# Performance work log

Hardware: AMD Instinct MI355X
Metric: run time of the kernel (lower is better)

The kernel has to match this reference:

```python
"""One layer of a conditioned hybrid bidirectional encoder trunk with parallel head groups, applied to two request groups that share the same weights.

Layer (Conformer macaron with adaLN conditioning):
  x += 1/2 * g1 * SwiGLU_1(mod(rmsnorm(x), sh1, sc1))
  x += g2 * W_out[ SWA-GQA-with-sink heads || MLA heads ](mod(rmsnorm(x), sh2, sc2))
  x += 1/2 * g3 * SwiGLU_2(mod(rmsnorm(x), sh3, sc3))
  x  = rmsnorm(x)
where (sh*, sc*, g*) = Linear(silu(c)) per sequence.

Inputs:  x_prompt (BATCH, SEQ, D_MODEL), x_sample (DEC_BATCH, DEC_SEQ, D_MODEL),
         c_prompt (BATCH, D_MODEL), c_sample (DEC_BATCH, D_MODEL), weights stacked over DEPTH.
Outputs: (y_prompt (BATCH, SEQ, D_MODEL), y_sample (DEC_BATCH, DEC_SEQ, D_MODEL)).
"""
import math
import jax, jax.numpy as jnp
from jax import lax
import numpy as np

D_MODEL = 1024
BATCH = 4
SEQ = 8192
DEPTH = 1
DEC_BATCH = 8
DEC_SEQ = 4096

D_FF = 2816
N_HEADS_A = 8
N_KV_A = 2
HEAD_DIM_A = 64
GROUP_A = N_HEADS_A // N_KV_A
WINDOW = 128
BLOCK = 128
N_HEADS_B = 8
Q_LORA = 256
KV_LORA = 128
NOPE_B = 64
ROPE_B = 32
QK_DIM_B = NOPE_B + ROPE_B
V_DIM_B = 64
ROPE_THETA = 10000.0
EPS = 1e-6
A_Q = N_HEADS_A * HEAD_DIM_A
A_KV = N_KV_A * HEAD_DIM_A
IN_WIDTH = A_Q + 2 * A_KV + Q_LORA + KV_LORA + ROPE_B
MIX_WIDTH = N_HEADS_A * HEAD_DIM_A + N_HEADS_B * V_DIM_B
N_MOD = 9


def rmsnorm(x, g):
    xf = x.astype(jnp.float32)
    y = xf * lax.rsqrt(jnp.mean(xf * xf, axis=-1, keepdims=True) + EPS)
    return (y * g.astype(jnp.float32)).astype(x.dtype)


def modulate(h, shift, scale):
    return h * (1 + scale[:, None, :]) + shift[:, None, :]


def rope(x):
    S, d = x.shape[1], x.shape[-1]
    pos = jnp.arange(S, dtype=jnp.float32)
    inv = ROPE_THETA ** (-jnp.arange(0, d, 2, dtype=jnp.float32) / d)
    ang = pos[:, None] * inv[None, :]
    cos = jnp.cos(ang)[None, :, None, :]
    sin = jnp.sin(ang)[None, :, None, :]
    xf = x.astype(jnp.float32)
    x1, x2 = xf[..., : d // 2], xf[..., d // 2:]
    out = jnp.concatenate([x1 * cos - x2 * sin, x2 * cos + x1 * sin], axis=-1)
    return out.astype(x.dtype)


def swiglu(h, wg, wu, wd):
    return (jax.nn.silu(h @ wg) * (h @ wu)) @ wd


def window_attention(q, k, v, sink):
    B, S, H, d = q.shape
    nb = S // BLOCK
    qb = q.reshape(B, nb, BLOCK, N_KV_A, GROUP_A, d)
    pad = ((0, 0), (BLOCK, BLOCK), (0, 0), (0, 0))
    kp = jnp.pad(k, pad).reshape(B, nb + 2, BLOCK, N_KV_A, d)
    vp = jnp.pad(v, pad).reshape(B, nb + 2, BLOCK, N_KV_A, d)
    kw = jnp.concatenate([kp[:, :-2], kp[:, 1:-1], kp[:, 2:]], axis=2)
    vw = jnp.concatenate([vp[:, :-2], vp[:, 1:-1], vp[:, 2:]], axis=2)
    s = jnp.einsum('bnqhgd,bnjhd->bnhgqj', qb, kw).astype(jnp.float32) / math.sqrt(d)
    qi = jnp.arange(BLOCK)[:, None]
    kj = jnp.arange(3 * BLOCK)[None, :]
    band = jnp.abs(kj - BLOCK - qi) <= WINDOW
    kpos = jnp.arange(nb)[:, None] * BLOCK + jnp.arange(3 * BLOCK)[None, :] - BLOCK
    inside = (kpos >= 0) & (kpos < S)
    mask = band[None, :, :] & inside[:, None, :]
    s = jnp.where(mask[None, :, None, None, :, :], s, -1e30)
    sk = sink.astype(jnp.float32).reshape(N_KV_A, GROUP_A)[None, None, :, :, None, None]
    m = jnp.maximum(jnp.max(s, axis=-1, keepdims=True), sk)
    p = jnp.exp(s - m)
    p = p / (jnp.sum(p, axis=-1, keepdims=True) + jnp.exp(sk - m))
    o = jnp.einsum('bnhgqj,bnjhd->bnqhgd', p.astype(v.dtype), vw)
    return o.reshape(B, S, H * d)


def dense_attention(q, k, v):
    B, S, H, dq = q.shape
    nb = S // BLOCK
    qb = q.reshape(B, nb, BLOCK, H, dq).transpose(1, 0, 2, 3, 4)
    scale = 1.0 / math.sqrt(dq)

    def one(qblk):
        s = jnp.einsum('bqhd,bkhd->bhqk', qblk, k).astype(jnp.float32) * scale
        p = jax.nn.softmax(s, axis=-1)
        return jnp.einsum('bhqk,bkhd->bqhd', p.astype(v.dtype), v)

    o = lax.map(one, qb)
    return o.transpose(1, 0, 2, 3, 4).reshape(B, S, H * v.shape[-1])


def token_mixing(h, w_in, swa_q_norm, swa_k_norm, swa_sink, mla_q_lora_norm, mla_w_uq,
                 mla_kv_lora_norm, mla_w_ukv, mla_q_norm, mla_k_norm, w_out):
    B, S, _ = h.shape
    z = h @ w_in
    cuts = np.cumsum([A_Q, A_KV, A_KV, Q_LORA, KV_LORA]).tolist()
    qa, ka, va, cq, ckv, kr = jnp.split(z, cuts, axis=-1)
    qa = rope(rmsnorm(qa.reshape(B, S, N_HEADS_A, HEAD_DIM_A), swa_q_norm))
    ka = rope(rmsnorm(ka.reshape(B, S, N_KV_A, HEAD_DIM_A), swa_k_norm))
    va = va.reshape(B, S, N_KV_A, HEAD_DIM_A)
    oa = window_attention(qa, ka, va, swa_sink)
    qb = (rmsnorm(cq, mla_q_lora_norm) @ mla_w_uq).reshape(B, S, N_HEADS_B, QK_DIM_B)
    kv = (rmsnorm(ckv, mla_kv_lora_norm) @ mla_w_ukv).reshape(B, S, N_HEADS_B, NOPE_B + V_DIM_B)
    k_nope, vb = kv[..., :NOPE_B], kv[..., NOPE_B:]
    k_rope = jnp.broadcast_to(kr[:, :, None, :], (B, S, N_HEADS_B, ROPE_B))
    kb = jnp.concatenate([k_nope, k_rope], axis=-1)
    qb = rmsnorm(qb, mla_q_norm)
    kb = rmsnorm(kb, mla_k_norm)
    qb = jnp.concatenate([qb[..., :NOPE_B], rope(qb[..., NOPE_B:])], axis=-1)
    kb = jnp.concatenate([kb[..., :NOPE_B], rope(kb[..., NOPE_B:])], axis=-1)
    ob = dense_attention(qb, kb, vb)
    return jnp.concatenate([oa, ob], axis=-1) @ w_out


def setup_inputs(seed: int = 0) -> dict:
    key = jax.random.key(seed)
    ks = jax.random.split(key, 32)
    f32 = jnp.float32

    def nrm(k, shape, std):
        return jax.random.normal(k, shape, f32) * std

    def gain(k, dim):
        return 1.0 + 0.02 * jax.random.normal(k, (DEPTH, dim), f32)

    L = DEPTH
    return {
        "x_prompt": nrm(ks[0], (BATCH, SEQ, D_MODEL), 1.0),
        "x_sample": nrm(ks[1], (DEC_BATCH, DEC_SEQ, D_MODEL), 1.0),
        "c_prompt": nrm(ks[2], (BATCH, D_MODEL), 1.0),
        "c_sample": nrm(ks[3], (DEC_BATCH, D_MODEL), 1.0),
        "ada_w": nrm(ks[4], (L, D_MODEL, N_MOD * D_MODEL), D_MODEL ** -0.5),
        "ada_b": nrm(ks[5], (L, N_MOD * D_MODEL), 0.02),
        "ffn1_norm": gain(ks[6], D_MODEL),
        "ffn1_wg": nrm(ks[7], (L, D_MODEL, D_FF), D_MODEL ** -0.5),
        "ffn1_wu": nrm(ks[8], (L, D_MODEL, D_FF), D_MODEL ** -0.5),
        "ffn1_wd": nrm(ks[9], (L, D_FF, D_MODEL), D_FF ** -0.5),
        "mix_norm": gain(ks[10], D_MODEL),
        "w_in": nrm(ks[11], (L, D_MODEL, IN_WIDTH), D_MODEL ** -0.5),
        "swa_q_norm": gain(ks[12], HEAD_DIM_A),
        "swa_k_norm": gain(ks[13], HEAD_DIM_A),
        "swa_sink": nrm(ks[14], (L, N_HEADS_A), 0.5),
        "mla_q_lora_norm": gain(ks[15], Q_LORA),
        "mla_w_uq": nrm(ks[16], (L, Q_LORA, N_HEADS_B * QK_DIM_B), Q_LORA ** -0.5),
        "mla_kv_lora_norm": gain(ks[17], KV_LORA),
        "mla_w_ukv": nrm(ks[18], (L, KV_LORA, N_HEADS_B * (NOPE_B + V_DIM_B)), KV_LORA ** -0.5),
        "mla_q_norm": gain(ks[19], QK_DIM_B),
        "mla_k_norm": gain(ks[20], QK_DIM_B),
        "w_out": nrm(ks[21], (L, MIX_WIDTH, D_MODEL), MIX_WIDTH ** -0.5),
        "ffn2_norm": gain(ks[22], D_MODEL),
        "ffn2_wg": nrm(ks[23], (L, D_MODEL, D_FF), D_MODEL ** -0.5),
        "ffn2_wu": nrm(ks[24], (L, D_MODEL, D_FF), D_MODEL ** -0.5),
        "ffn2_wd": nrm(ks[25], (L, D_FF, D_MODEL), D_FF ** -0.5),
        "final_norm": gain(ks[26], D_MODEL),
    }


def reference(x_prompt, x_sample, c_prompt, c_sample, ada_w, ada_b, ffn1_norm, ffn1_wg, ffn1_wu,
              ffn1_wd, mix_norm, w_in, swa_q_norm, swa_k_norm, swa_sink, mla_q_lora_norm, mla_w_uq,
              mla_kv_lora_norm, mla_w_ukv, mla_q_norm, mla_k_norm, w_out, ffn2_norm, ffn2_wg,
              ffn2_wu, ffn2_wd, final_norm):
    def trunk(x, c):
        for l in range(DEPTH):
            mod = jax.nn.silu(c) @ ada_w[l] + ada_b[l]
            sh1, sc1, g1, sh2, sc2, g2, sh3, sc3, g3 = jnp.split(mod, N_MOD, axis=-1)
            h = modulate(rmsnorm(x, ffn1_norm[l]), sh1, sc1)
            x = x + 0.5 * g1[:, None, :] * swiglu(h, ffn1_wg[l], ffn1_wu[l], ffn1_wd[l])
            h = modulate(rmsnorm(x, mix_norm[l]), sh2, sc2)
            y = token_mixing(h, w_in[l], swa_q_norm[l], swa_k_norm[l], swa_sink[l],
                             mla_q_lora_norm[l], mla_w_uq[l], mla_kv_lora_norm[l], mla_w_ukv[l],
                             mla_q_norm[l], mla_k_norm[l], w_out[l])
            x = x + g2[:, None, :] * y
            h = modulate(rmsnorm(x, ffn2_norm[l]), sh3, sc3)
            x = x + 0.5 * g3[:, None, :] * swiglu(h, ffn2_wg[l], ffn2_wu[l], ffn2_wd[l])
            x = rmsnorm(x, final_norm[l])
        return x

    y_prompt = trunk(x_prompt, c_prompt)
    y_sample = trunk(x_sample, c_sample)
    return (y_prompt, y_sample)
```

## Files before the change

kernel.hip:

```cpp
#include <hip/hip_runtime.h>
#include <hip/hip_cooperative_groups.h>
#include <cstdio>
#include <cstdint>
namespace cg = cooperative_groups;
namespace pg8 {
#define PG8_LAS __attribute__((address_space(3)))
typedef unsigned short bf16_t;
typedef short bf16x8 __attribute__((ext_vector_type(8)));
typedef float f32x4 __attribute__((ext_vector_type(4)));
typedef unsigned u32x4 __attribute__((ext_vector_type(4)));
constexpr int BM = 256, BK = 64, HALF = 128, HTB = HALF * BK * 2  , STAGE_BYTES = 8 * HTB, NXCD = 8, WGM = 8;

__host__ __device__ __forceinline__ int lds_byte(int r, int c) { const int st = (r >> 4) * 2 + (c >> 5), rr = r & 15, cc = c & 31, ob = rr * 64 + cc * 2; return st * 1024 + (ob ^ (((ob >> 9) & 1) << 5)); }
__host__ __device__ __forceinline__ void stage_rc(int b, int& R, int& C) { const int st = b / 1024, sb = b % 1024, swz = sb ^ (((sb >> 9) & 1) << 5); R = (st >> 1) * 16 + swz / 64; C = (st & 1) * 32 + (swz % 64) / 2; }
__host__ __device__ __forceinline__ int perm32(int rho) { const int n = rho >> 4, i = rho & 15; return 8 * (i >> 2) + 4 * n + (i & 3); }
struct Unit { int pm, pn; };
struct Gemm { const bf16_t* A; const bf16_t* Bt; int M, N, K, lda; };

struct StaticOrder {
    int nM, nN, nwg, G, c;
    __host__ __device__ void init(int M, int N, int G_, int c_) { nM = M / BM; nN = N / BM; nwg = nM * nN; G = G_; c = c_; }
    __host__ __device__ bool next(int i, Unit& u) const {
        const long L = (long)i * G + c; if (L >= nwg) return false;
        int wgid = (int)L; { const int q = nwg / NXCD, r = nwg % NXCD, xcd = wgid % NXCD, off = wgid / NXCD; wgid = (xcd < r ? xcd * (q + 1) : r * (q + 1) + (xcd - r) * q) + off; }
// ... 239 lines not shown
}

struct Args { const float* in[27]; float* out; unsigned char* ws; };

__device__ __forceinline__ void transpose_item(const float* W, int K, int N, bf16_t* WT, int mode, LAS float* scr, int item, int lane) {
    const int nblk = N / 32, kb = item / nblk, nb = item % nblk, k0 = 64 * kb, n0 = 32 * nb;
    int d0 = n0;
    if (mode == 1) d0 = (n0 >> 7) * 256 + (n0 & 127);
    else if (mode == 2) d0 = (n0 >> 7) * 256 + 128 + (n0 & 127);
#pragma unroll 8
    for (int i = 0; i < 32; ++i) { const int kk = 2 * i + (lane >> 5); scr[kk * 33 + (lane & 31)] = W[(size_t)(k0 + kk) * N + n0 + (lane & 31)]; }
    asm volatile("s_waitcnt lgkmcnt(0)" ::: "memory");
    const int c = lane & 7;
#pragma unroll
    for (int j = 0; j < 4; ++j) { const int n = (lane >> 3) + 8 * j; const LAS float* s = scr + (8 * c) * 33 + n;
        u32x4 o; o.x = pk2(s[0 * 33], s[1 * 33]); o.y = pk2(s[2 * 33], s[3 * 33]); o.z = pk2(s[4 * 33], s[5 * 33]); o.w = pk2(s[6 * 33], s[7 * 33]);
        *(u32x4*)(WT + (size_t)(d0 + n) * K + k0 + 8 * c) = o; }
    asm volatile("s_waitcnt lgkmcnt(0)" ::: "memory");
}

typedef const Args __attribute__((address_space(4)))* KArgs0;
__device__ __forceinline__ void phase0(KArgs0 ap, LAS unsigned char* lds, int tid, int wave, int lane) {
    unsigned char* ws = ap->ws;
    {
        LAS float* scr = (LAS float*)(lds + wave * 8704);
        const int gw = blockIdx.x * NWAVES + wave, NGW = gridDim.x * NWAVES;
        constexpr int I_G = (D / 64) * (FF / 32), I_D = (FF / 64) * (D / 32), I_IN = (D / 64) * (INW / 32), I_UQ = (256 / 64) * (768 / 32), I_UKV = (128 / 64) * (1024 / 32), I_OUT = (D / 64) * (D / 32);
        constexpr int NITEMS = 4 * I_G + 2 * I_D + I_IN + I_UQ + I_UKV + I_OUT;
        for (int it = gw; it < NITEMS; it += NGW) {
            int r = it;
            if (r < I_G) { transpose_item(ap->in[7], D, FF, (bf16_t*)(ws + WS_WGU1), 1, scr, r, lane); continue; } r -= I_G;
            if (r < I_G) { transpose_item(ap->in[8], D, FF, (bf16_t*)(ws + WS_WGU1), 2, scr, r, lane); continue; } r -= I_G;
            if (r < I_D) { transpose_item(ap->in[9], FF, D, (bf16_t*)(ws + WS_WD1), 0, scr, r, lane); continue; } r -= I_D;
            if (r < I_G) { transpose_item(ap->in[23], D, FF, (bf16_t*)(ws + WS_WGU2), 1, scr, r, lane); continue; } r -= I_G;
            if (r < I_G) { transpose_item(ap->in[24], D, FF, (bf16_t*)(ws + WS_WGU2), 2, scr, r, lane); continue; } r -= I_G;
            if (r < I_D) { transpose_item(ap->in[25], FF, D, (bf16_t*)(ws + WS_WD2), 0, scr, r, lane); continue; } r -= I_D;
            if (r < I_IN) { transpose_item(ap->in[11], D, INW, (bf16_t*)(ws + WS_WIN), 0, scr, r, lane); continue; } r -= I_IN;
            if (r < I_UQ) { transpose_item(ap->in[16], 256, 768, (bf16_t*)(ws + WS_WUQ), 0, scr, r, lane); continue; } r -= I_UQ;
            if (r < I_UKV) { transpose_item(ap->in[18], 256, 1024, (bf16_t*)(ws + WS_WUKV), 0, scr, r, lane); continue; } r -= I_UKV;
            transpose_item(ap->in[21], D, D, (bf16_t*)(ws + WS_WOUT), 0, scr, r, lane);
        }
        { for (int i = blockIdx.x * NT + tid; i < 1024 * 16; i += gridDim.x * NT) *(u32x4*)(ws + WS_WUKV + (size_t)(i >> 4) * 512 + 256 + (i & 15) * 16) = (u32x4){0u, 0u, 0u, 0u}; }
        { u32x4* p = (u32x4*)(ws + WS_WIN + (size_t)INW * D * 2); const int n16 = (ZW - INW) * D * 2 / 16;
          for (int i = blockIdx.x * NT + tid; i < n16; i += gridDim.x * NT) p[i] = (u32x4){0u, 0u, 0u, 0u}; }
    }
    __syncthreads();
    {
        LAS float* sc = (LAS float*)lds;
        float* mod = (float*)(ws + WS_MOD);
        const float* adaw = ap->in[4]; const float* adab = ap->in[5];
        for (int item = blockIdx.x; item < 18 * 16; item += gridDim.x) {
            const int cb = item % 18, kc = item / 18;
            __syncthreads();
            for (int i = tid; i < 12 * 64; i += NT) { const int s = i >> 6, kk = i & 63;
                const float c = (s < 4) ? ap->in[2][s * D + kc * 64 + kk] : ap->in[3][(s - 4) * D + kc * 64 + kk];
                sc[i] = c / (1.0f + __expf(-c)); }
            __syncthreads();
            const int col = cb * 512 + tid;
            float acc[12];
#pragma unroll
            for (int s = 0; s < 12; ++s) acc[s] = 0.f;
            const float* wp = adaw + (size_t)(kc * 64) * MODW + col;
#pragma unroll 8
            for (int kk = 0; kk < 64; ++kk) { const float w = wp[(size_t)kk * MODW];
#pragma unroll
                for (int s = 0; s < 12; ++s) acc[s] += sc[s * 64 + kk] * w; }
            const float b = (kc == 0) ? adab[col] : 0.f;
#pragma unroll
            for (int s = 0; s < 12; ++s) atomicAdd(mod + s * MODW + col, acc[s] + b);
        }
    }
}

__device__ __forceinline__ void norm_mod_phase(const float* x, const float* gain, const float* mod  , int shoff, int seq_shift, bf16_t* H, int wave, int lane) {
    const int gw = blockIdx.x * NWAVES + wave, NGW = gridDim.x * NWAVES;
    f32x4 gv[4];
#pragma unroll
    for (int j = 0; j < 4; ++j) gv[j] = *(const f32x4*)(gain + 256 * j + 4 * lane);
    for (int m = gw; m < GM; m += NGW) {
        const f32x4* xr = (const f32x4*)(x + (size_t)m * D) + lane;
        f32x4 v[4]; float s = 0.f;
#pragma unroll
        for (int j = 0; j < 4; ++j) { v[j] = xr[64 * j]; s += (v[j].x * v[j].x + v[j].y * v[j].y) + (v[j].z * v[j].z + v[j].w * v[j].w); }
        const float rstd = 1.0f / sqrtf(wave_sum(s) * (1.0f / D) + EPS);
        const float* mp = mod + (size_t)(m >> seq_shift) * MODW + shoff;
        u32x2* o8 = (u32x2*)(H + (size_t)m * D) + lane;
#pragma unroll
        for (int j = 0; j < 4; ++j) { const f32x4 sh = *(const f32x4*)(mp + 256 * j + 4 * lane), sc = *(const f32x4*)(mp + D + 256 * j + 4 * lane);
            const f32x4 y = v[j] * rstd * gv[j] * (sc + 1.0f) + sh; u32x2 w; w.x = pk2(y.x, y.y); w.y = pk2(y.z, y.w); o8[64 * j] = w; }
    }
}
__device__ __forceinline__ void final_norm_phase(float* x, const float* gain, int wave, int lane) {
    const int gw = blockIdx.x * NWAVES + wave, NGW = gridDim.x * NWAVES;
    f32x4 gv[4];
#pragma unroll
    for (int j = 0; j < 4; ++j) gv[j] = *(const f32x4*)(gain + 256 * j + 4 * lane);
    for (int m = gw; m < GM; m += NGW) {
        f32x4* xr = (f32x4*)(x + (size_t)m * D) + lane;
        f32x4 v[4]; float s = 0.f;
#pragma unroll
        for (int j = 0; j < 4; ++j) { v[j] = xr[64 * j]; s += (v[j].x * v[j].x + v[j].y * v[j].y) + (v[j].z * v[j].z + v[j].w * v[j].w); }
        const float rstd = 1.0f / sqrtf(wave_sum(s) * (1.0f / D) + EPS);
#pragma unroll
        for (int j = 0; j < 4; ++j) xr[64 * j] = v[j] * rstd * gv[j];
    }
}

__device__ __forceinline__ float oct_sum(float v) { v += swz_xor<1>(v); v += swz_xor<2>(v); v += swz_xor<4>(v); return v; }

__device__ __forceinline__ void post1_phase(bf16_t* Z, int Smask, const float* gq, const float* gk, const float* gcq, const float* gckv, int wave, int lane) {
    const int gw = blockIdx.x * NWAVES + wave, NGW = gridDim.x * NWAVES;
    const int sub = lane & 7, hq = lane >> 3;
    float invf[4], gq0[4], gq1[4], gk0[4], gk1[4];
#pragma unroll
    for (int e = 0; e < 4; ++e) { const int i = 4 * sub + e; invf[e] = exp2f(-(float)i * (LOG2_THETA / 32.0f)); gq0[e] = gq[i]; gq1[e] = gq[i + 32]; gk0[e] = gk[i]; gk1[e] = gk[i + 32]; }
    const float gc0 = gcq[4 * lane], gc1 = gcq[4 * lane + 1], gc2 = gcq[4 * lane + 2], gc3 = gcq[4 * lane + 3];
    const float gv0 = gckv[2 * lane], gv1 = gckv[2 * lane + 1];
    const bool kact = lane < 16;
    for (int m = gw; m < GM; m += NGW) {
        bf16_t* z = Z + (size_t)m * ZW;
        u32x2* pq0 = (u32x2*)(z + hq * 64 + 4 * sub); u32x2* pq1 = (u32x2*)(z + hq * 64 + 32 + 4 * sub);
        u32x2* pk0 = (u32x2*)(z + 512 + (hq & 1) * 64 + 4 * sub); u32x2* pk1 = (u32x2*)(z + 512 + (hq & 1) * 64 + 32 + 4 * sub);
        u32x2* pc = (u32x2*)(z + 768) + lane; unsigned* pv = (unsigned*)(z + 1024) + lane;
        const u32x2 wq0 = *pq0, wq1 = *pq1, wk0 = *pk0, wk1 = *pk1, wc = *pc; const unsigned wv = *pv;
        const float pos = (float)(m & Smask);
        float sn[4], cs[4];
#pragma unroll
        for (int e = 0; e < 4; ++e) sincosf(pos * invf[e], &sn[e], &cs[e]);
        {
            const float a[4] = {bflo(wq0.x), bfhi(wq0.x), bflo(wq0.y), bfhi(wq0.y)}, b[4] = {bflo(wq1.x), bfhi(wq1.x), bflo(wq1.y), bfhi(wq1.y)};
            float ss = 0.f;
#pragma unroll
            for (int e = 0; e < 4; ++e) ss += a[e] * a[e] + b[e] * b[e];
            const float rstd = 1.0f / sqrtf(oct_sum(ss) * (1.0f / 64.0f) + EPS) * (0.125f * LOG2E);
            float o0[4], o1[4];
#pragma unroll
            for (int e = 0; e < 4; ++e) { const float y1 = a[e] * rstd * gq0[e], y2 = b[e] * rstd * gq1[e]; o0[e] = y1 * cs[e] - y2 * sn[e]; o1[e] = y2 * cs[e] + y1 * sn[e]; }
            u32x2 w; w.x = pk2(o0[0], o0[1]); w.y = pk2(o0[2], o0[3]); *pq0 = w; w.x = pk2(o1[0], o1[1]); w.y = pk2(o1[2], o1[3]); *pq1 = w;
        }
        {
            const float a[4] = {bflo(wk0.x), bfhi(wk0.x), bflo(wk0.y), bfhi(wk0.y)}, b[4] = {bflo(wk1.x), bfhi(wk1.x), bflo(wk1.y), bfhi(wk1.y)};
            float ss = 0.f;
#pragma unroll
            for (int e = 0; e < 4; ++e) ss += a[e] * a[e] + b[e] * b[e];
            const float rstd = 1.0f / sqrtf(oct_sum(ss) * (1.0f / 64.0f) + EPS);
            float o0[4], o1[4];
#pragma unroll
            for (int e = 0; e < 4; ++e) { const float y1 = a[e] * rstd * gk0[e], y2 = b[e] * rstd * gk1[e]; o0[e] = y1 * cs[e] - y2 * sn[e]; o1[e] = y2 * cs[e] + y1 * sn[e]; }
            if (kact) { u32x2 w; w.x = pk2(o0[0], o0[1]); w.y = pk2(o0[2], o0[3]); *pk0 = w; w.x = pk2(o1[0], o1[1]); w.y = pk2(o1[2], o1[3]); *pk1 = w; }
        }
        {
            const float a0 = bflo(wc.x), a1 = bfhi(wc.x), a2 = bflo(wc.y), a3 = bfhi(wc.y);
            const float rstd = 1.0f / sqrtf(wave_sum((a0 * a0 + a1 * a1) + (a2 * a2 + a3 * a3)) * (1.0f / 256.0f) + EPS);
            u32x2 o; o.x = pk2(a0 * rstd * gc0, a1 * rstd * gc1); o.y = pk2(a2 * rstd * gc2, a3 * rstd * gc3); *pc = o;
        }
        {
            const float a0 = bflo(wv), a1 = bfhi(wv);
            const float rstd = 1.0f / sqrtf(wave_sum(a0 * a0 + a1 * a1) * (1.0f / 128.0f) + EPS);
            *pv = pk2(a0 * rstd * gv0, a1 * rstd * gv1);
        }
    }
}

__device__ __forceinline__ void post2_phase(bf16_t* QB, const bf16_t* KV, const bf16_t* Z, bf16_t* KB, int Smask, const float* gq, const float* gk, int wave, int lane) {
    const int gw = blockIdx.x * NWAVES + wave, NGW = gridDim.x * NWAVES;
    const int sub = lane & 7, h = lane >> 3;
    float gqn[8], gkn[8], gqr[4], gkr[4], invf[2];
#pragma unroll
    for (int e = 0; e < 8; ++e) { gqn[e] = gq[8 * sub + e]; gkn[e] = gk[8 * sub + e]; }
#pragma unroll
    for (int e = 0; e < 2; ++e) { const int i = 2 * sub + e; invf[e] = exp2f(-(float)i * (LOG2_THETA / 16.0f)); gqr[e] = gq[64 + i]; gqr[2 + e] = gq[80 + i]; gkr[e] = gk[64 + i]; gkr[2 + e] = gk[80 + i]; }
    const float qscl = 0.10206207261596577f * LOG2E;
    for (int m = gw; m < GM; m += NGW) {
        bf16_t* q = QB + (size_t)m * 768 + h * 96; const bf16_t* kv = KV + (size_t)m * 1024 + h * 128; bf16_t* kb = KB + (size_t)m * 768 + h * 96;
        const bf16_t* kr = Z + (size_t)m * ZW + 1152;
        const u32x4 wq = *(const u32x4*)(q + 8 * sub); const unsigned wqa = *(const unsigned*)(q + 64 + 2 * sub), wqb = *(const unsigned*)(q + 80 + 2 * sub);
        const u32x4 wk = *(const u32x4*)(kv + 8 * sub); const unsigned wka = *(const unsigned*)(kr + 2 * sub), wkb = *(const unsigned*)(kr + 16 + 2 * sub);
        const float pos = (float)(m & Smask);
        float sn[2], cs[2];
#pragma unroll
        for (int e = 0; e < 2; ++e) sincosf(pos * invf[e], &sn[e], &cs[e]);
        {
            const float n[8] = {bflo(wq.x), bfhi(wq.x), bflo(wq.y), bfhi(wq.y), bflo(wq.z), bfhi(wq.z), bflo(wq.w), bfhi(wq.w)};
            const float r0[2] = {bflo(wqa), bfhi(wqa)}, r1[2] = {bflo(wqb), bfhi(wqb)};
            float ss = r0[0] * r0[0] + r0[1] * r0[1] + r1[0] * r1[0] + r1[1] * r1[1];
#pragma unroll
            for (int e = 0; e < 8; ++e) ss += n[e] * n[e];
            const float rstd = 1.0f / sqrtf(oct_sum(ss) * (1.0f / 96.0f) + EPS) * qscl;
            u32x4 o; o.x = pk2(n[0] * rstd * gqn[0], n[1] * rstd * gqn[1]); o.y = pk2(n[2] * rstd * gqn[2], n[3] * rstd * gqn[3]);
            o.z = pk2(n[4] * rstd * gqn[4], n[5] * rstd * gqn[5]); o.w = pk2(n[6] * rstd * gqn[6], n[7] * rstd * gqn[7]);
            float a[2], b[2];
#pragma unroll
            for (int e = 0; e < 2; ++e) { const float y0 = r0[e] * rstd * gqr[e], y1 = r1[e] * rstd * gqr[2 + e]; a[e] = y0 * cs[e] - y1 * sn[e]; b[e] = y1 * cs[e] + y0 * sn[e]; }
            *(u32x4*)(q + 8 * sub) = o; *(unsigned*)(q + 64 + 2 * sub) = pk2(a[0], a[1]); *(unsigned*)(q + 80 + 2 * sub) = pk2(b[0], b[1]);
        }
        {
            const float n[8] = {bflo(wk.x), bfhi(wk.x), bflo(wk.y), bfhi(wk.y), bflo(wk.z), bfhi(wk.z), bflo(wk.w), bfhi(wk.w)};
            const float r0[2] = {bflo(wka), bfhi(wka)}, r1[2] = {bflo(wkb), bfhi(wkb)};
            float ss = r0[0] * r0[0] + r0[1] * r0[1] + r1[0] * r1[0] + r1[1] * r1[1];
#pragma unroll
            for (int e = 0; e < 8; ++e) ss += n[e] * n[e];
            const float rstd = 1.0f / sqrtf(oct_sum(ss) * (1.0f / 96.0f) + EPS);
            u32x4 o; o.x = pk2(n[0] * rstd * gkn[0], n[1] * rstd * gkn[1]); o.y = pk2(n[2] * rstd * gkn[2], n[3] * rstd * gkn[3]);
            o.z = pk2(n[4] * rstd * gkn[4], n[5] * rstd * gkn[5]); o.w = pk2(n[6] * rstd * gkn[6], n[7] * rstd * gkn[7]);
            float a[2], b[2];
#pragma unroll
            for (int e = 0; e < 2; ++e) { const float y0 = r0[e] * rstd * gkr[e], y1 = r1[e] * rstd * gkr[2 + e]; a[e] = y0 * cs[e] - y1 * sn[e]; b[e] = y1 * cs[e] + y0 * sn[e]; }
            *(u32x4*)(kb + 8 * sub) = o; *(unsigned*)(kb + 64 + 2 * sub) = pk2(a[0], a[1]); *(unsigned*)(kb + 80 + 2 * sub) = pk2(b[0], b[1]);
        }
    }
}

#define XB_TMO      128
#define XB_XCNT(j)  (256  + 64 * (j))
#define XB_XSUB(j)  (1280 + 64 * (j))
#define XB_XGEN(j)  (2304 + 64 * (j))
#define XB_TOP      3328
#define XB_TOPGEN   3392
#define XCD_BAR_WORDS 3456
#define XB_SPIN_CAP (1u << 22)

__device__ __forceinline__ unsigned xb_ld(unsigned* p)              { return __hip_atomic_load(p, __ATOMIC_RELAXED, __HIP_MEMORY_SCOPE_AGENT); }
__device__ __forceinline__ unsigned xb_add(unsigned* p, unsigned v) { return __hip_atomic_fetch_add(p, v, __ATOMIC_RELAXED, __HIP_MEMORY_SCOPE_AGENT); }
__device__ __forceinline__ unsigned xb_xcc_id() { return (unsigned)__builtin_amdgcn_s_getreg((3 << 11) | 20) & 0xFu; }
#define XB_SPIN(cond, bar) do { unsigned _sp = 0; while (cond) { __builtin_amdgcn_s_sleep(1); \
    if ((++_sp & 255u) == 0u) { if (xb_ld(&(bar)[XB_TMO])) break; if (_sp > XB_SPIN_CAP) { atomicAdd(&(bar)[XB_TMO], 1u); break; } } } } while (0)

struct XcdBarrier {
    unsigned* bar; unsigned x;
    volatile LAS unsigned* st;
};

__device__ __forceinline__ XcdBarrier xcd_barrier_post(unsigned* bar, volatile LAS unsigned* st, bool leader) {
    XcdBarrier b; b.bar = bar; b.x = xb_xcc_id(); b.st = st;
    if (leader) (void)xb_add(&bar[XB_XCNT(b.x)], 1u);
    return b;
}
__device__ __forceinline__ void xcd_barrier_complete(unsigned* bar, unsigned x, unsigned& nloc, unsigned& nx) {
    const unsigned G = gridDim.x * gridDim.y * gridDim.z;
    unsigned sum, cnt, mine, sp = 0u;
    for (;;) {
        sum = 0u; cnt = 0u; mine = 0u;
#pragma unroll
        for (unsigned j = 0; j < 16; ++j) { const unsigned c = xb_ld(&bar[XB_XCNT(j)]); sum += c; cnt += (c > 0u) ? 1u : 0u; mine = (j == x) ? c : mine; }
        if (sum == G) break;
        __builtin_amdgcn_s_sleep(1);
        if ((++sp & 255u) == 0u) { if (xb_ld(&bar[XB_TMO])) break; if (sp > XB_SPIN_CAP) { atomicAdd(&bar[XB_TMO], 1u); break; } }
    }
    nloc = mine > 0u ? mine : 1u; nx = cnt > 0u ? cnt : 1u;
}

__device__ __forceinline__ void xcd_barrier(const XcdBarrier& b, bool leader) {
    asm volatile("s_waitcnt vmcnt(0)" ::: "memory");
    __syncthreads();
    if (leader) {
        unsigned* bar = b.bar;
        __builtin_amdgcn_s_waitcnt(0);
        unsigned nloc = b.st[0], nx = b.st[1];
        if (nloc == 0u) { xcd_barrier_complete(bar, b.x, nloc, nx); b.st[0] = nloc; b.st[1] = nx; }
        const unsigned old = xb_add(&bar[XB_XSUB(b.x)], 1u);
        const unsigned gen = old / nloc;
        if (old + 1u == (gen + 1u) * nloc) {
            __builtin_amdgcn_fence(__ATOMIC_RELEASE, "agent");
            asm volatile("s_waitcnt vmcnt(0)" ::: "memory");
            const unsigned og = xb_add(&bar[XB_TOP], 1u);
            const unsigned tg = og / nx;
            if (og + 1u == (tg + 1u) * nx) xb_add(&bar[XB_TOPGEN], 1u);
            else XB_SPIN(xb_ld(&bar[XB_TOPGEN]) == tg, bar);
            __builtin_amdgcn_fence(__ATOMIC_ACQUIRE, "agent");
            xb_add(&bar[XB_XGEN(b.x)], 1u);
            asm volatile("s_waitcnt vmcnt(0)" ::: "memory");
        } else {
            XB_SPIN(xb_ld(&bar[XB_XGEN(b.x)]) == gen, bar);
            __builtin_amdgcn_fence(__ATOMIC_ACQUIRE, "agent");
            asm volatile("s_waitcnt vmcnt(0)" ::: "memory");
        }
    }
    __syncthreads();
}

__device__ __forceinline__ int crow(int r, int hi) { return (r & 3) + 8 * (r >> 2) + 4 * hi; }
#define MFMA32(a, b, c) __builtin_amdgcn_mfma_f32_32x32x16_bf16((a), (b), (c), 0, 0, 0)
constexpr int ATT_VP = 192;
template <int DQ> struct AttnCfg { static constexpr int KP = DQ * 2 + 16, KBUF = 64 * KP, VBUF = 64 * ATT_VP, CPR = DQ / 8, NKCH = 64 * CPR; };

template <int DQ, bool SWA>
__device__ __forceinline__ void attn_unit(const bf16_t* Qp, int ldq, const bf16_t* Kp, int ldk, const bf16_t* Vp, int ldv, bf16_t* Op, int ldo,
                                          int S, int q0, float sink_l2, LAS unsigned char* lds, int tid, int wave, int lane) {
    typedef AttnCfg<DQ> C;
    constexpr int NKS = DQ / 16;
    LAS unsigned char* Kb = lds;
    LAS unsigned char* Vb = lds + 2 * C::KBUF;
    LAS float* scr = (LAS float*)(lds + 2 * C::KBUF + 2 * C::VBUF) + wave * 64;
    const int r = lane & 31, h = lane >> 5;
    const int qw = q0 + wave * 32;
    bf16x8 qf[NKS];
#pragma unroll
    for (int ks = 0; ks < NKS; ++ks) qf[ks] = *(const bf16x8*)(Qp + (size_t)(qw + r) * ldq + 16 * ks + 8 * h);
    int t_lo = 0, t_hi = S / 64;
    if (SWA) { const int lo = q0 - 128 < 0 ? 0 : q0 - 128, hi = q0 + 384 > S ? S : q0 + 384; t_lo = lo / 64; t_hi = hi / 64; }
    const int vrow = tid >> 3, vch = tid & 7;
    const int k0row = tid / C::CPR, k0ch = tid % C::CPR;
    const int k1idx = tid + 512; const bool k1on = k1idx < C::NKCH; const int k1row = k1idx / C::CPR, k1ch = k1idx % C::CPR;
    u32x4 rv, rk0, rk1 = (u32x4){0u, 0u, 0u, 0u};
#define ATT_GLOAD(t) do { const size_t kb_ = (size_t)(t) * 64; \
        rv = *(const u32x4*)(Vp + (kb_ + vrow) * ldv + vch * 8); \
        rk0 = *(const u32x4*)(Kp + (kb_ + k0row) * ldk + k0ch * 8); \
        if (k1on) rk1 = *(const u32x4*)(Kp + (kb_ + k1row) * ldk + k1ch * 8); } while (0)
#define ATT_LSTORE(b) do { *(LAS u32x4*)(Vb + (b) * C::VBUF + vrow * ATT_VP + vch * 16) = rv; \
        *(LAS u32x4*)(Kb + (b) * C::KBUF + k0row * C::KP + k0ch * 16) = rk0; \
        if (k1on) *(LAS u32x4*)(Kb + (b) * C::KBUF + k1row * C::KP + k1ch * 16) = rk1; } while (0)
    float mref = SWA ? sink_l2 : -1e30f;
    float lsum = (SWA && h == 0) ? 1.0f : 0.0f;
    f32x16 o0, o1;
#pragma unroll
    for (int i = 0; i < 16; ++i) { o0[i] = 0.f; o1[i] = 0.f; }
    const int koff = r * C::KP + 16 * h;
    const int voff = (4 * h + ((lane & 15) >> 2)) * ATT_VP + ((lane >> 4) & 1) * 32 + (lane & 3) * 8;
    ATT_GLOAD(t_lo); ATT_LSTORE(0);
    __syncthreads();
    for (int t = t_lo; t < t_hi; ++t) {
        const int cur = (t - t_lo) & 1;
        const bool more = (t + 1 < t_hi);
        if (more) ATT_GLOAD(t + 1);
        bool need = true;
        if (SWA) need = (64 * t + 63 >= qw - 128) && (64 * t <= qw + 31 + 128);
        if (need) {
            const LAS unsigned char* kb = Kb + cur * C::KBUF + koff;
            f32x16 p0, p1;
#pragma unroll
            for (int i = 0; i < 16; ++i) { p0[i] = 0.f; p1[i] = 0.f; }
#pragma unroll
            for (int ks = 0; ks < NKS; ++ks) {
                const bf16x8 a0 = *(const LAS bf16x8*)(kb + ks * 32);
                const bf16x8 a1 = *(const LAS bf16x8*)(kb + 32 * C::KP + ks * 32);
                p0 = MFMA32(a0, qf[ks], p0);
                p1 = MFMA32(a1, qf[ks], p1);
            }
            if (SWA) {
                const int qpos = qw + r, kb0 = 64 * t + 4 * h;
#pragma unroll
                for (int i = 0; i < 16; ++i) { const int kp = kb0 + (i & 3) + 8 * (i >> 2); const int d0_ = kp - qpos, d1_ = d0_ + 32;
                    if (d0_ > 128 || d0_ < -128) p0[i] = -1e30f; if (d1_ > 128 || d1_ < -128) p1[i] = -1e30f; }
            }
            float mx = fmaxf(p0[0], p1[0]);
#pragma unroll
            for (int i = 1; i < 16; ++i) mx = fmaxf(mx, fmaxf(p0[i], p1[i]));
            mx = xhalf_max(mx);
            if (__any(mx > mref + 8.0f)) {
                const float mnew = fmaxf(mref, mx), alpha = __builtin_amdgcn_exp2f(mref - mnew);
                mref = mnew; lsum *= alpha;
                if (h == 0) scr[r] = alpha;
                asm volatile("s_waitcnt lgkmcnt(0)" ::: "memory");
#pragma unroll
                for (int g = 0; g < 4; ++g) { const f32x4 av = *(const LAS f32x4*)(scr + 8 * g + 4 * h);
#pragma unroll
                    for (int j = 0; j < 4; ++j) { o0[4 * g + j] *= av[j]; o1[4 * g + j] *= av[j]; } }
                asm volatile("s_waitcnt lgkmcnt(0)" ::: "memory");
            }
            float ps = 0.f;
#pragma unroll
            for (int i = 0; i < 16; ++i) { p0[i] = __builtin_amdgcn_exp2f(p0[i] - mref); p1[i] = __builtin_amdgcn_exp2f(p1[i] - mref); ps += p0[i] + p1[i]; }
            lsum += ps;
            bf16x8 pf[4];
#pragma unroll
            for (int s2 = 0; s2 < 2; ++s2) {
                u32x4 w0, w1;
                w0.x = pk2(p0[8 * s2 + 0], p0[8 * s2 + 1]); w0.y = pk2(p0[8 * s2 + 2], p0[8 * s2 + 3]); w0.z = pk2(p0[8 * s2 + 4], p0[8 * s2 + 5]); w0.w = pk2(p0[8 * s2 + 6], p0[8 * s2 + 7]);
                w1.x = pk2(p1[8 * s2 + 0], p1[8 * s2 + 1]); w1.y = pk2(p1[8 * s2 + 2], p1[8 * s2 + 3]); w1.z = pk2(p1[8 * s2 + 4], p1[8 * s2 + 5]); w1.w = pk2(p1[8 * s2 + 6], p1[8 * s2 + 7]);
                pf[s2] = __builtin_bit_cast(bf16x8, w0); pf[2 + s2] = __builtin_bit_cast(bf16x8, w1);
            }
            const LAS unsigned char* vb = Vb + cur * C::VBUF + voff;
#pragma unroll
            for (int s = 0; s < 4; ++s) {
                const v4i16_t l0 = __builtin_amdgcn_ds_read_tr16_b64_v4i16((LAS v4i16_t*)(vb + (16 * s) * ATT_VP));
                const v4i16_t h0 = __builtin_amdgcn_ds_read_tr16_b64_v4i16((LAS v4i16_t*)(vb + (16 * s + 8) * ATT_VP));
                const v4i16_t l1 = __builtin_amdgcn_ds_read_tr16_b64_v4i16((LAS v4i16_t*)(vb + (16 * s) * ATT_VP + 64));
                const v4i16_t h1 = __builtin_amdgcn_ds_read_tr16_b64_v4i16((LAS v4i16_t*)(vb + (16 * s + 8) * ATT_VP + 64));
                const bf16x8 v0 = (bf16x8){l0[0], l0[1], l0[2], l0[3], h0[0], h0[1], h0[2], h0[3]};
                const bf16x8 v1 = (bf16x8){l1[0], l1[1], l1[2], l1[3], h1[0], h1[1], h1[2], h1[3]};
                o0 = MFMA32(pf[s], v0, o0);
                o1 = MFMA32(pf[s], v1, o1);
            }
        }
        if (more) ATT_LSTORE(cur ^ 1);
        __syncthreads();
    }
    lsum = xhalf_sum(lsum);
    if (h == 0) scr[r] = 1.0f / lsum;
    asm volatile("s_waitcnt lgkmcnt(0)" ::: "memory");
#pragma unroll
    for (int g = 0; g < 4; ++g) { const f32x4 av = *(const LAS f32x4*)(scr + 8 * g + 4 * h);
#pragma unroll
        for (int j = 0; j < 4; ++j) { const int q = qw + 8 * g + 4 * h + j; bf16_t* op = Op + (size_t)q * ldo + r;
            op[0] = (bf16_t)f2bf(o0[4 * g + j] * av[j]); op[32] = (bf16_t)f2bf(o1[4 * g + j] * av[j]); } }
    asm volatile("s_waitcnt lgkmcnt(0)" ::: "memory");
#undef ATT_GLOAD
#undef ATT_LSTORE
}

template <class Epi>
__device__ __forceinline__ void run_gemm(LAS unsigned char* lds, const bf16_t* A, int lda, const bf16_t* Bt, int N, int K, const Epi& E, int tid) {
    int bx = (int)blockIdx.x; asm volatile("" : "+s"(bx), "+s"(A), "+s"(Bt));
    pg8::Gemm g{A, Bt, GM, N, K, lda}; pg8::StaticOrder S; S.init(GM, N, (int)gridDim.x, bx);
    pg8::gemm_phase<Epi, pg8::StaticOrder, true, true>(lds, g, S, E, tid);
}

typedef const Args __attribute__((address_space(4)))* KArgs;
#define PHASE_BEGIN() KArgs ap = (KArgs)__builtin_amdgcn_kernarg_segment_ptr(); asm volatile("" : "+s"(ap)); \
    unsigned char* ws = ap->ws; (void)ws; \
    int lane; asm volatile("v_mbcnt_lo_u32_b32 %0, -1, 0\n\tv_mbcnt_hi_u32_b32 %0, -1, %0" : "=v"(lane)); const int wave = wave_s, tid = wave_s * 64 + lane; (void)tid; \
    const float* xin = ap->in[g]; (void)xin; float* out = ap->out + (size_t)g * GM * D; (void)out; \
    const float* mod = (const float*)(ws + WS_MOD) + (size_t)(g ? 4 : 0) * MODW; (void)mod; \
    const int S = g ? 4096 : 8192, seq_shift = g ? 12 : 13, nseq = g ? 8 : 4; (void)S; (void)seq_shift; (void)nseq
#define WSP(off) ((bf16_t*)(ws + (off)))

__global__ void __launch_bounds__(NT, 2) fwd_kernel(Args a) {
    extern __shared__ __attribute__((aligned(16))) unsigned char lds_raw[];
    cg::grid_group grid = cg::this_grid();
    LAS unsigned char* lds = (LAS unsigned char*)lds_raw;
    const int wave_s = __builtin_amdgcn_readfirstlane((int)threadIdx.x >> 6);
    volatile LAS unsigned* bar_st = (volatile LAS unsigned*)(lds + 131072);
    if (threadIdx.x < 2) bar_st[threadIdx.x] = 0u;
    __syncthreads();
    { const int g = 0; PHASE_BEGIN(); (void)xcd_barrier_post((unsigned*)(ws + WS_BAR), bar_st, tid == 0); phase0(ap, lds, tid, wave, lane); }
    grid.sync();
#define SEAM() do { const int g = 0; PHASE_BEGIN(); XcdBarrier b_; b_.bar = (unsigned*)(ws + WS_BAR); b_.x = xb_xcc_id(); b_.st = bar_st; xcd_barrier(b_, tid == 0); } while (0)

    for (int g = 0; g < 2; ++g) {
        { PHASE_BEGIN(); norm_mod_phase(xin, ap->in[6], mod, 0, seq_shift, WSP(WS_H), wave, lane); }
        SEAM();
        { PHASE_BEGIN(); run_gemm(lds, WSP(WS_H), D, WSP(WS_WGU1), 2 * FF, D, pg8::EpiSwiGLU{WSP(WS_ACT), FF}, tid); }
        SEAM();
        { PHASE_BEGIN(); run_gemm(lds, WSP(WS_ACT), FF, WSP(WS_WD1), D, FF, pg8::EpiResid{xin, out, mod + 2 * D, seq_shift, 0.5f}, tid); }
        SEAM();
        { PHASE_BEGIN(); norm_mod_phase(out, ap->in[10], mod, 3 * D, seq_shift, WSP(WS_H), wave, lane); }
        SEAM();
        { PHASE_BEGIN(); run_gemm(lds, WSP(WS_H), D, WSP(WS_WIN), ZW, D, pg8::EpiPlain{WSP(WS_Z), ZW}, tid); }
        SEAM();
        { PHASE_BEGIN(); post1_phase(WSP(WS_Z), S - 1, ap->in[12], ap->in[13], ap->in[15], ap->in[17], wave, lane); }
        SEAM();
        { PHASE_BEGIN(); run_gemm(lds, WSP(WS_Z) + 768, ZW, WSP(WS_WUQ), 768, 256, pg8::EpiPlain{WSP(WS_QB), 768}, tid); }
        { PHASE_BEGIN(); run_gemm(lds, WSP(WS_Z) + 1024, ZW, WSP(WS_WUKV), 1024, 256, pg8::EpiPlain{WSP(WS_KV), 1024}, tid); }
        SEAM();
        { PHASE_BEGIN(); post2_phase(WSP(WS_QB), WSP(WS_KV), WSP(WS_Z), WSP(WS_KB), S - 1, ap->in[19], ap->in[20], wave, lane); }
        SEAM();
        {
            PHASE_BEGIN();
            bf16_t* H = WSP(WS_H); bf16_t* Z = WSP(WS_Z); bf16_t* QB = WSP(WS_QB); bf16_t* KV = WSP(WS_KV); bf16_t* KB = WSP(WS_KB);
            const int nqb = S / 256, nunits = nseq * 8 * nqb;
            const int G = (int)gridDim.x, bx = (int)blockIdx.x;
            const int vcu = (G % 8 == 0) ? (bx % 8) * (G / 8) + bx / 8 : bx;
            for (int u = vcu; u < 2 * nunits; u += G) {
                const bool dense = u < nunits; const int uu = dense ? u : u - nunits;
                const int qb = uu % nqb, hd = (uu / nqb) & 7, s = uu / (nqb * 8);
                const size_t r0 = (size_t)s * S;
                if (dense)
                    attn_unit<96, false>(QB + r0 * 768 + hd * 96, 768, KB + r0 * 768 + hd * 96, 768, KV + r0 * 1024 + hd * 128 + 64, 1024,
                                         H + r0 * 1024 + 512 + hd * 64, 1024, S, qb * 256, 0.f, lds, tid, wave, lane);
                else
                    attn_unit<64, true>(Z + r0 * ZW + hd * 64, ZW, Z + r0 * ZW + 512 + (hd >> 2) * 64, ZW, Z + r0 * ZW + 640 + (hd >> 2) * 64, ZW,
                                        H + r0 * 1024 + hd * 64, 1024, S, qb * 256, ap->in[14][hd] * LOG2E, lds, tid, wave, lane);
            }
        }
        SEAM();
        { PHASE_BEGIN(); run_gemm(lds, WSP(WS_H), D, WSP(WS_WOUT), D, D, pg8::EpiResid{out, out, mod + 5 * D, seq_shift, 1.0f}, tid); }
        SEAM();
        { PHASE_BEGIN(); norm_mod_phase(out, ap->in[22], mod, 6 * D, seq_shift, WSP(WS_H), wave, lane); }
        SEAM();
        { PHASE_BEGIN(); run_gemm(lds, WSP(WS_H), D, WSP(WS_WGU2), 2 * FF, D, pg8::EpiSwiGLU{WSP(WS_ACT), FF}, tid); }
        SEAM();
        { PHASE_BEGIN(); run_gemm(lds, WSP(WS_ACT), FF, WSP(WS_WD2), D, FF, pg8::EpiResid{out, out, mod + 8 * D, seq_shift, 0.5f}, tid); }
        SEAM();
        { PHASE_BEGIN(); final_norm_phase(out, ap->in[26], wave, lane); }
    }
}

extern "C" void kernel_launch(void* const* d_in, const int* in_sizes, int n_in, void* d_out, int out_size, void* d_ws, size_t ws_size, hipStream_t stream) {
    static int grid = 0;
    if (grid == 0) {
        int dev = 0, cus = 0, per_cu = 0;
        hipGetDevice(&dev);
        hipDeviceGetAttribute(&cus, hipDeviceAttributeMultiprocessorCount, dev);
        hipFuncSetAttribute((const void*)fwd_kernel, hipFuncAttributeMaxDynamicSharedMemorySize, LDS_BYTES);
        hipOccupancyMaxActiveBlocksPerMultiprocessor(&per_cu, (const void*)fwd_kernel, NT, LDS_BYTES);
        if (per_cu < 1) per_cu = 1;
        if (per_cu > 1) per_cu = 1;
        grid = cus * per_cu;
        if (n_in != 27 || ws_size < WS_END) fprintf(stderr, "kernel_launch: unexpected n_in %d or ws_size %zu\n", n_in, ws_size);
    }
    hipMemsetAsync((char*)d_ws, 0, CTL_ZERO_BYTES, stream);
    Args a{};
    for (int i = 0; i < 27; ++i) a.in[i] = (const float*)d_in[i];
    a.out = (float*)d_out; a.ws = (unsigned char*)d_ws;
    void* args[] = {&a};
    hipError_t e = hipLaunchCooperativeKernel((const void*)fwd_kernel, dim3(grid), dim3(NT), args, LDS_BYTES, stream);
    if (e != hipSuccess) fprintf(stderr, "cooperative launch failed: %s (grid %d)\n", hipGetErrorString(e), grid);
}
```

Before: 4.831 ms.

## Deepen attention K/V prefetch, fold max into MFMA init, rowsum via MFMA

The attention inner loop is unrolled by two, and global K/V loads are issued two tiles ahead through register staging. LDS reads for K and V are batched ahead of compute using scheduling barriers. The running max is now subtracted by seeding the score MFMA accumulators with -max, and the softmax denominator is accumulated by an extra MFMA against a ones vector instead of scalar adds. The sink term is added at the end. This aims to cut VALU work and hide memory latency, at the cost of more registers and a loop that assumes an even tile count.

```diff
diff --git a/kernel.hip b/kernel.hip
--- a/kernel.hip
+++ b/kernel.hip
@@ -565,41 +565,48 @@
     const int vrow = tid >> 3, vch = tid & 7;
     const int k0row = tid / C::CPR, k0ch = tid % C::CPR;
     const int k1idx = tid + 512; const bool k1on = k1idx < C::NKCH; const int k1row = k1idx / C::CPR, k1ch = k1idx % C::CPR;
-    u32x4 rv, rk0, rk1 = (u32x4){0u, 0u, 0u, 0u};
-#define ATT_GLOAD(t) do { const size_t kb_ = (size_t)(t) * 64; \
-        rv = *(const u32x4*)(Vp + (kb_ + vrow) * ldv + vch * 8); \
-        rk0 = *(const u32x4*)(Kp + (kb_ + k0row) * ldk + k0ch * 8); \
-        if (k1on) rk1 = *(const u32x4*)(Kp + (kb_ + k1row) * ldk + k1ch * 8); } while (0)
-#define ATT_LSTORE(b) do { *(LAS u32x4*)(Vb + (b) * C::VBUF + vrow * ATT_VP + vch * 16) = rv; \
-        *(LAS u32x4*)(Kb + (b) * C::KBUF + k0row * C::KP + k0ch * 16) = rk0; \
-        if (k1on) *(LAS u32x4*)(Kb + (b) * C::KBUF + k1row * C::KP + k1ch * 16) = rk1; } while (0)
-    float mref = SWA ? sink_l2 : -1e30f;
-    float lsum = (SWA && h == 0) ? 1.0f : 0.0f;
-    f32x16 o0, o1;
-#pragma unroll
-    for (int i = 0; i < 16; ++i) { o0[i] = 0.f; o1[i] = 0.f; }
+    u32x4 rvA, rk0A, rk1A = (u32x4){0u, 0u, 0u, 0u};
+    const unsigned vofs = (unsigned)(vrow * ldv + vch * 8), k0ofs = (unsigned)(k0row * ldk + k0ch * 8), k1ofs = (unsigned)(k1row * ldk + k1ch * 8);
+#define ATT_GLOAD(X, t) do { const bf16_t* Vt_ = Vp + (size_t)(t) * 64 * ldv; const bf16_t* Kt_ = Kp + (size_t)(t) * 64 * ldk; \
+        rv##X = *(const u32x4*)(Vt_ + vofs); \
+        rk0##X = *(const u32x4*)(Kt_ + k0ofs); \
+        if (k1on) rk1##X = *(const u32x4*)(Kt_ + k1ofs); } while (0)
+#define ATT_LSTORE(X, b) do { *(LAS u32x4*)(Vb + (b) * C::VBUF + vrow * ATT_VP + vch * 16) = rv##X; \
+        *(LAS u32x4*)(Kb + (b) * C::KBUF + k0row * C::KP + k0ch * 16) = rk0##X; \
+        if (k1on) *(LAS u32x4*)(Kb + (b) * C::KBUF + k1row * C::KP + k1ch * 16) = rk1##X; } while (0)
+    float mref = SWA ? sink_l2 : 0.0f;
+    f32x16 o0, o1, o2, negm;
+#pragma unroll
+    for (int i = 0; i < 16; ++i) { o0[i] = 0.f; o1[i] = 0.f; o2[i] = 0.f; negm[i] = -mref; }
+    const bf16x8 ones = (bf16x8){0x3F80, 0x3F80, 0x3F80, 0x3F80, 0x3F80, 0x3F80, 0x3F80, 0x3F80};
     const int koff = r * C::KP + 16 * h;
     const int voff = (4 * h + ((lane & 15) >> 2)) * ATT_VP + ((lane >> 4) & 1) * 32 + (lane & 3) * 8;
-    ATT_GLOAD(t_lo); ATT_LSTORE(0);
+    ATT_GLOAD(A, t_lo); ATT_LSTORE(A, 0);
+    if (t_lo + 1 < t_hi) ATT_GLOAD(A, t_lo + 1);
     __syncthreads();
-    for (int t = t_lo; t < t_hi; ++t) {
-        const int cur = (t - t_lo) & 1;
-        const bool more = (t + 1 < t_hi);
-        if (more) ATT_GLOAD(t + 1);
+    auto step = [&](const int t, const int cur, u32x4& rvX, u32x4& rk0X, u32x4& rk1X) __attribute__((always_inline)) {
         bool need = true;
         if (SWA) need = (64 * t + 63 >= qw - 128) && (64 * t <= qw + 31 + 128);
         if (need) {
             const LAS unsigned char* kb = Kb + cur * C::KBUF + koff;
-            f32x16 p0, p1;
-#pragma unroll
-            for (int i = 0; i < 16; ++i) { p0[i] = 0.f; p1[i] = 0.f; }
-#pragma unroll
-            for (int ks = 0; ks < NKS; ++ks) {
-                const bf16x8 a0 = *(const LAS bf16x8*)(kb + ks * 32);
-                const bf16x8 a1 = *(const LAS bf16x8*)(kb + 32 * C::KP + ks * 32);
-                p0 = MFMA32(a0, qf[ks], p0);
-                p1 = MFMA32(a1, qf[ks], p1);
+            bf16x8 ka[NKS], kc[NKS];
+#pragma unroll
+            for (int ks = 0; ks < NKS; ++ks) { ka[ks] = *(const LAS bf16x8*)(kb + ks * 32); kc[ks] = *(const LAS bf16x8*)(kb + 32 * C::KP + ks * 32); }
+            __builtin_amdgcn_sched_barrier(0);
+            f32x16 p0 = negm, p1 = negm;
+#pragma unroll
+            for (int ks = 0; ks < NKS; ++ks) { p0 = MFMA32(ka[ks], qf[ks], p0); p1 = MFMA32(kc[ks], qf[ks], p1); }
+            __builtin_amdgcn_sched_barrier(0);
+            const LAS unsigned char* vb = Vb + cur * C::VBUF + voff;
+            v4i16_t vl0[4], vh0[4], vl1[4], vh1[4];
+#pragma unroll
+            for (int s = 0; s < 4; ++s) {
+                vl0[s] = __builtin_amdgcn_ds_read_tr16_b64_v4i16((LAS v4i16_t*)(vb + (16 * s) * ATT_VP));
+                vh0[s] = __builtin_amdgcn_ds_read_tr16_b64_v4i16((LAS v4i16_t*)(vb + (16 * s + 8) * ATT_VP));
+                vl1[s] = __builtin_amdgcn_ds_read_tr16_b64_v4i16((LAS v4i16_t*)(vb + (16 * s) * ATT_VP + 64));
+                vh1[s] = __builtin_amdgcn_ds_read_tr16_b64_v4i16((LAS v4i16_t*)(vb + (16 * s + 8) * ATT_VP + 64));
             }
+            __builtin_amdgcn_sched_barrier(0);
             if (SWA) {
                 const int qpos = qw + r, kb0 = 64 * t + 4 * h;
 #pragma unroll
@@ -610,21 +617,21 @@
 #pragma unroll
             for (int i = 1; i < 16; ++i) mx = fmaxf(mx, fmaxf(p0[i], p1[i]));
             mx = xhalf_max(mx);
-            if (__any(mx > mref + 8.0f)) {
-                const float mnew = fmaxf(mref, mx), alpha = __builtin_amdgcn_exp2f(mref - mnew);
-                mref = mnew; lsum *= alpha;
+            if (__any(mx > 8.0f)) {
+                const float dl = fmaxf(mx, 0.0f), alpha = __builtin_amdgcn_exp2f(-dl);
+                mref += dl;
+#pragma unroll
+                for (int i = 0; i < 16; ++i) { p0[i] -= dl; p1[i] -= dl; negm[i] = -mref; }
                 if (h == 0) scr[r] = alpha;
                 asm volatile("s_waitcnt lgkmcnt(0)" ::: "memory");
 #pragma unroll
                 for (int g = 0; g < 4; ++g) { const f32x4 av = *(const LAS f32x4*)(scr + 8 * g + 4 * h);
 #pragma unroll
-                    for (int j = 0; j < 4; ++j) { o0[4 * g + j] *= av[j]; o1[4 * g + j] *= av[j]; } }
+                    for (int j = 0; j < 4; ++j) { o0[4 * g + j] *= av[j]; o1[4 * g + j] *= av[j]; o2[4 * g + j] *= av[j]; } }
                 asm volatile("s_waitcnt lgkmcnt(0)" ::: "memory");
             }
-            float ps = 0.f;
-#pragma unroll
-            for (int i = 0; i < 16; ++i) { p0[i] = __builtin_amdgcn_exp2f(p0[i] - mref); p1[i] = __builtin_amdgcn_exp2f(p1[i] - mref); ps += p0[i] + p1[i]; }
-            lsum += ps;
+#pragma unroll
+            for (int i = 0; i < 16; ++i) { p0[i] = __builtin_amdgcn_exp2f(p0[i]); p1[i] = __builtin_amdgcn_exp2f(p1[i]); }
             bf16x8 pf[4];
 #pragma unroll
             for (int s2 = 0; s2 < 2; ++s2) {
@@ -633,30 +640,32 @@
                 w1.x = pk2(p1[8 * s2 + 0], p1[8 * s2 + 1]); w1.y = pk2(p1[8 * s2 + 2], p1[8 * s2 + 3]); w1.z = pk2(p1[8 * s2 + 4], p1[8 * s2 + 5]); w1.w = pk2(p1[8 * s2 + 6], p1[8 * s2 + 7]);
                 pf[s2] = __builtin_bit_cast(bf16x8, w0); pf[2 + s2] = __builtin_bit_cast(bf16x8, w1);
             }
-            const LAS unsigned char* vb = Vb + cur * C::VBUF + voff;
+            __builtin_amdgcn_sched_barrier(0);
 #pragma unroll
             for (int s = 0; s < 4; ++s) {
-                const v4i16_t l0 = __builtin_amdgcn_ds_read_tr16_b64_v4i16((LAS v4i16_t*)(vb + (16 * s) * ATT_VP));
-                const v4i16_t h0 = __builtin_amdgcn_ds_read_tr16_b64_v4i16((LAS v4i16_t*)(vb + (16 * s + 8) * ATT_VP));
-                const v4i16_t l1 = __builtin_amdgcn_ds_read_tr16_b64_v4i16((LAS v4i16_t*)(vb + (16 * s) * ATT_VP + 64));
-                const v4i16_t h1 = __builtin_amdgcn_ds_read_tr16_b64_v4i16((LAS v4i16_t*)(vb + (16 * s + 8) * ATT_VP + 64));
-                const bf16x8 v0 = (bf16x8){l0[0], l0[1], l0[2], l0[3], h0[0], h0[1], h0[2], h0[3]};
-                const bf16x8 v1 = (bf16x8){l1[0], l1[1], l1[2], l1[3], h1[0], h1[1], h1[2], h1[3]};
+                const bf16x8 v0 = (bf16x8){vl0[s][0], vl0[s][1], vl0[s][2], vl0[s][3], vh0[s][0], vh0[s][1], vh0[s][2], vh0[s][3]};
+                const bf16x8 v1 = (bf16x8){vl1[s][0], vl1[s][1], vl1[s][2], vl1[s][3], vh1[s][0], vh1[s][1], vh1[s][2], vh1[s][3]};
                 o0 = MFMA32(pf[s], v0, o0);
                 o1 = MFMA32(pf[s], v1, o1);
+                o2 = MFMA32(pf[s], ones, o2);
             }
         }
-        if (more) ATT_LSTORE(cur ^ 1);
+        if (t + 1 < t_hi) { *(LAS u32x4*)(Vb + (cur ^ 1) * C::VBUF + vrow * ATT_VP + vch * 16) = rvX;
+            *(LAS u32x4*)(Kb + (cur ^ 1) * C::KBUF + k0row * C::KP + k0ch * 16) = rk0X;
+            if (k1on) *(LAS u32x4*)(Kb + (cur ^ 1) * C::KBUF + k1row * C::KP + k1ch * 16) = rk1X; }
+        if (t + 2 < t_hi) { const bf16_t* Vt_ = Vp + (size_t)(t + 2) * 64 * ldv; const bf16_t* Kt_ = Kp + (size_t)(t + 2) * 64 * ldk;
+            rvX = *(const u32x4*)(Vt_ + vofs);
+            rk0X = *(const u32x4*)(Kt_ + k0ofs);
+            if (k1on) rk1X = *(const u32x4*)(Kt_ + k1ofs); }
         __syncthreads();
-    }
-    lsum = xhalf_sum(lsum);
-    if (h == 0) scr[r] = 1.0f / lsum;
-    asm volatile("s_waitcnt lgkmcnt(0)" ::: "memory");
-#pragma unroll
-    for (int g = 0; g < 4; ++g) { const f32x4 av = *(const LAS f32x4*)(scr + 8 * g + 4 * h);
-#pragma unroll
-        for (int j = 0; j < 4; ++j) { const int q = qw + 8 * g + 4 * h + j; bf16_t* op = Op + (size_t)q * ldo + r;
-            op[0] = (bf16_t)f2bf(o0[4 * g + j] * av[j]); op[32] = (bf16_t)f2bf(o1[4 * g + j] * av[j]); } }
+    };
+    for (int t = t_lo; t < t_hi; t += 2) { step(t, 0, rvA, rk0A, rk1A); step(t + 1, 1, rvA, rk0A, rk1A); }
+    if (SWA) { if (h == 0) scr[r] = __builtin_amdgcn_exp2f(sink_l2 - mref); asm volatile("s_waitcnt lgkmcnt(0)" ::: "memory"); }
+#pragma unroll
+    for (int g = 0; g < 4; ++g) { f32x4 sv = (f32x4){0.f, 0.f, 0.f, 0.f}; if (SWA) sv = *(const LAS f32x4*)(scr + 8 * g + 4 * h);
+#pragma unroll
+        for (int j = 0; j < 4; ++j) { const int q = qw + 8 * g + 4 * h + j; bf16_t* op = Op + (size_t)q * ldo + r; const float rl = 1.0f / (o2[4 * g + j] + sv[j]);
+            op[0] = (bf16_t)f2bf(o0[4 * g + j] * rl); op[32] = (bf16_t)f2bf(o1[4 * g + j] * rl); } }
     asm volatile("s_waitcnt lgkmcnt(0)" ::: "memory");
 #undef ATT_GLOAD
 #undef ATT_LSTORE
```

Result: no change. 4.797 ms (-0.7%).
